# Kernel tuning notes

Measured on AMD Instinct MI355X. Metric: run time of the kernel, lower is better.

## Reference

```python
import jax, jax.numpy as jnp
from jax import lax
import numpy as np

D_MODEL = 1024
BATCH = 8
SEQ = 4096
DEPTH = 4

GRID_W = 64
CTX_LEN = 256
D_MIX = D_MODEL
CONV_W = D_MIX // 4
CONV_GROUPS = 4
CONV_K = 31
GLA_W = D_MIX // 4
GLA_HEADS = 4
GLA_DV = GLA_W // GLA_HEADS
GLA_DK = GLA_DV // 2
GLA_RANK = 16
GLA_GATE_NORM = 16.0
GLA_CHUNK = 64
ATT_W = D_MIX - CONV_W - GLA_W
HEAD_DIM = 64
N_HEADS = ATT_W // HEAD_DIM
N_KV_HEADS = 2
Q_BLOCK = 128
ROPE_BASE = 10000.0
ROT_FREQS = HEAD_DIM // 4
D_FF = 2816
N_MOD = 9
EPS = 1e-6
IN_SIZES = (CONV_W, CONV_W, GLA_HEADS * GLA_DK, GLA_HEADS * GLA_DK, GLA_W, GLA_W,
            GLA_RANK, GLA_RANK, ATT_W, N_KV_HEADS * HEAD_DIM, N_KV_HEADS * HEAD_DIM)
IN_WIDTH = sum(IN_SIZES)


def rms_norm(x, g):
    xf = x.astype(jnp.float32)
    y = xf * lax.rsqrt(jnp.mean(xf * xf, axis=-1, keepdims=True) + EPS)
    return (y * g.astype(jnp.float32)).astype(x.dtype)


def pre(x, mod, j, g):
    return rms_norm(x, g) * (1 + mod[:, :, 3 * j + 1]) + mod[:, :, 3 * j]


def half_ffn(x, mod, j, g, w1, w2):
    gu = pre(x, mod, j, g) @ w1
    a, u = jnp.split(gu, 2, axis=-1)
    return x + 0.5 * mod[:, :, 3 * j + 2] * ((jax.nn.silu(a) * u) @ w2)


def split_proj(p):
    idx = np.cumsum(np.array(IN_SIZES))[:-1].tolist()
    return jnp.split(p, idx, axis=-1)


def conv_module(a, gate, w_dw, b_dw, g, b):
    h = a * jax.nn.sigmoid(gate)
    h = lax.conv_general_dilated(h, w_dw[:, None, :].astype(h.dtype), window_strides=(1,),
                                 padding=[(CONV_K // 2, CONV_K // 2)],
                                 dimension_numbers=('NWC', 'WIO', 'NWC'),
                                 feature_group_count=CONV_W) + b_dw
    B, T, C = h.shape
    hf = h.astype(jnp.float32).reshape(B, T, CONV_GROUPS, C // CONV_GROUPS)
    mu = jnp.mean(hf, axis=-1, keepdims=True)
    var = jnp.mean(jnp.square(hf - mu), axis=-1, keepdims=True)
    hf = ((hf - mu) * lax.rsqrt(var + EPS)).reshape(B, T, C) * g + b
    return jax.nn.silu(hf).astype(a.dtype)


def gla_inputs(p, w_gate, b_gate):
    B, T, _ = p[2].shape
    f = lambda t, d: t.astype(jnp.float32).reshape(B, T, GLA_HEADS, d)
    q = f(p[2], GLA_DK) * (GLA_DK ** -0.5)
    k = f(p[3], GLA_DK)
    v = f(p[4], GLA_DV)
    la_f = f(jax.nn.log_sigmoid(p[6].astype(jnp.float32) @ w_gate[0].astype(jnp.float32)
                                 + b_gate[0].astype(jnp.float32)) / GLA_GATE_NORM, GLA_DK)
    la_b = f(jax.nn.log_sigmoid(p[7].astype(jnp.float32) @ w_gate[1].astype(jnp.float32)
                                 + b_gate[1].astype(jnp.float32)) / GLA_GATE_NORM, GLA_DK)
    return q, k, v, la_f, la_b


def gla_chunked(q, k, v, log_a, s0):
    B, T, H, DK = q.shape
    DV = v.shape[-1]
    C = GLA_CHUNK
    N = T // C
    q = q.reshape(B, N, C, H, DK)
    k = k.reshape(B, N, C, H, DK)
    v = v.reshape(B, N, C, H, DV)
    bcum = jnp.cumsum(log_a.reshape(B, N, C, H, DK), axis=2)
    b_last = bcum[:, :, -1]
    q_e = q * jnp.exp(bcum)
    k_e = k * jnp.exp(-bcum)
    k_end = k * jnp.exp(b_last[:, :, None] - bcum)
    mask = jnp.tril(jnp.ones((C, C), dtype=bool))
    att = jnp.where(mask, jnp.einsum('bnihd,bnjhd->bnhij', q_e, k_e), 0.0)
    o = jnp.einsum('bnhij,bnjhv->bnihv', att, v)
    ds = jnp.einsum('bnjhd,bnjhv->bnhdv', k_end, v)
    decay = jnp.exp(b_last)

    def step(s, inp):
        dec, d = inp
        return dec[..., None] * s + d, s

    s_fin, s_start = lax.scan(step, s0, (jnp.moveaxis(decay, 1, 0), jnp.moveaxis(ds, 1, 0)))
    s_start = jnp.moveaxis(s_start, 0, 1)
    o = o + jnp.einsum('bnihd,bnhdv->bnihv', q_e, s_start)
    return o.reshape(B, T, H, DV), s_fin


def gla_bidir(q, k, v, la_f, la_b, s0_f, s0_b):
    flip = lambda t: jnp.flip(t, axis=1)
    o_f, s_f = gla_chunked(q, k, v, la_f, s0_f)
    o_b, s_b = gla_chunked(flip(q), flip(k), flip(v), flip(la_b), s0_b)
    return o_f + flip(o_b), s_f, s_b


def gla_output(o, r, g):
    B, T = r.shape[:2]
    on = rms_norm(o, g).reshape(B, T, GLA_W)
    return (on * jax.nn.silu(r.astype(jnp.float32))).astype(r.dtype)


def rope2d(x, cos, sin):
    B, T, H, HD = x.shape
    xr = x.reshape(B, T, H, 2, 2, HD // 4)
    x1, x2 = xr[..., 0, :], xr[..., 1, :]
    c, s = cos[:, None], sin[:, None]
    out = jnp.stack([x1 * c - x2 * s, x2 * c + x1 * s], axis=-2)
    return out.reshape(B, T, H, HD).astype(x.dtype)


def group_q(q):
    B, T, H, HD = q.shape
    return (q * (HD ** -0.5)).reshape(B, T, N_KV_HEADS, H // N_KV_HEADS, HD)


def attend(qi, k, v):
    s = jnp.einsum('bqkgd,bskd->bkgqs', qi, k).astype(jnp.float32)
    p = jax.nn.softmax(s, axis=-1).astype(v.dtype)
    return jnp.einsum('bkgqs,bskd->bqkgd', p, v)


def attention_latent(q, k_all, v_all):
    B, S = q.shape[:2]
    nb = S // Q_BLOCK
    qg = group_q(q)
    qb = jnp.moveaxis(qg.reshape(B, nb, Q_BLOCK, *qg.shape[2:]), 1, 0)
    o = lax.map(lambda qi: attend(qi, k_all, v_all), qb)
    return jnp.moveaxis(o, 0, 1).reshape(B, S, ATT_W)


def token_mix(hx, hc, cos, sin, w_in, w_out, w_dw, b_dw, cn_g, cn_b, w_gate, b_gate,
              gla_g, qn_g, kn_g, last):
    B, S, _ = hx.shape
    L = hc.shape[1]
    px = split_proj(hx @ w_in)
    pc = split_proj(hc @ w_in)
    conv_x = conv_module(px[0], px[1], w_dw, b_dw, cn_g, cn_b)
    qx, kx, vx, lfx, lbx = gla_inputs(px, w_gate, b_gate)
    qc, kc, vc, lfc, lbc = gla_inputs(pc, w_gate, b_gate)
    zeros = jnp.zeros((B, GLA_HEADS, GLA_DK, GLA_DV), jnp.float32)
    o_c, s_f, s_b = gla_bidir(qc, kc, vc, lfc, lbc, zeros, zeros)
    o_x, _, _ = gla_bidir(qx, kx, vx, lfx, lbx, s_f, s_b)
    gla_x = gla_output(o_x, px[5], gla_g)
    aqx = rope2d(rms_norm(px[8].reshape(B, S, N_HEADS, HEAD_DIM), qn_g), cos, sin)
    akx = rope2d(rms_norm(px[9].reshape(B, S, N_KV_HEADS, HEAD_DIM), kn_g), cos, sin)
    avx = px[10].reshape(B, S, N_KV_HEADS, HEAD_DIM)
    akc = rms_norm(pc[9].reshape(B, L, N_KV_HEADS, HEAD_DIM), kn_g)
    avc = pc[10].reshape(B, L, N_KV_HEADS, HEAD_DIM)
    k_all = jnp.concatenate([akc, akx], axis=1)
    v_all = jnp.concatenate([avc, avx], axis=1)
    att_x = attention_latent(aqx, k_all, v_all)
    y_x = jnp.concatenate([conv_x, gla_x, att_x], axis=-1) @ w_out
    if last:
        return y_x, None
    conv_c = conv_module(pc[0], pc[1], w_dw, b_dw, cn_g, cn_b)
    gla_c = gla_output(o_c, pc[5], gla_g)
    aqc = rms_norm(pc[8].reshape(B, L, N_HEADS, HEAD_DIM), qn_g)
    att_c = attend(group_q(aqc), akc, avc).reshape(B, L, ATT_W)
    y_c = jnp.concatenate([conv_c, gla_c, att_c], axis=-1) @ w_out
    return y_x, y_c


def layer(x, ctx, mod_x, mod_c, cos, sin, g_norm, w_ffn_in, w_ffn_out, w_in, w_out, w_dw, b_dw,
          cn_g, cn_b, w_gate, b_gate, gla_g, qn_g, kn_g, last):
    x = half_ffn(x, mod_x, 0, g_norm[0], w_ffn_in[0], w_ffn_out[0])
    ctx = half_ffn(ctx, mod_c, 0, g_norm[0], w_ffn_in[0], w_ffn_out[0])
    hx = pre(x, mod_x, 1, g_norm[1])
    hc = pre(ctx, mod_c, 1, g_norm[1])
    y_x, y_c = token_mix(hx, hc, cos, sin, w_in, w_out, w_dw, b_dw, cn_g, cn_b, w_gate, b_gate,
                         gla_g, qn_g, kn_g, last)
    x = x + mod_x[:, :, 5] * y_x
    x = half_ffn(x, mod_x, 2, g_norm[2], w_ffn_in[1], w_ffn_out[1])
    if not last:
        ctx = ctx + mod_c[:, :, 5] * y_c
        ctx = half_ffn(ctx, mod_c, 2, g_norm[2], w_ffn_in[1], w_ffn_out[1])
    return x, ctx


def setup_inputs(seed: int = 0) -> dict:
    key = jax.random.key(seed)
    ks = jax.random.split(key, 20)
    nrm = lambda k, shape, s: jax.random.normal(k, shape, jnp.float32) * s
    D = D_MODEL
    return {
        "x": nrm(ks[0], (BATCH, SEQ, D), 1.0),
        "c": nrm(ks[1], (BATCH, D), 1.0),
        "ctx": nrm(ks[2], (BATCH, CTX_LEN, D), 1.0),
        "c_ctx": nrm(ks[3], (D,), 1.0),
        "w_ada": nrm(ks[4], (DEPTH, D, N_MOD * D), 0.5 * D ** -0.5),
        "b_ada": nrm(ks[5], (DEPTH, N_MOD * D), 0.02),
        "g_norm": 1.0 + nrm(ks[6], (DEPTH, 3, D), 0.02),
        "w_ffn_in": nrm(ks[7], (DEPTH, 2, D, 2 * D_FF), D ** -0.5),
        "w_ffn_out": nrm(ks[8], (DEPTH, 2, D_FF, D), D_FF ** -0.5),
        "w_in": nrm(ks[9], (DEPTH, D, IN_WIDTH), D ** -0.5),
        "w_out": nrm(ks[10], (DEPTH, D_MIX, D), D_MIX ** -0.5),
        "w_dw": nrm(ks[11], (DEPTH, CONV_K, CONV_W), CONV_K ** -0.5),
        "b_dw": nrm(ks[12], (DEPTH, CONV_W), 0.02),
        "conv_norm_g": 1.0 + nrm(ks[13], (DEPTH, CONV_W), 0.02),
        "conv_norm_b": nrm(ks[14], (DEPTH, CONV_W), 0.02),
        "w_gla_gate": nrm(ks[15], (DEPTH, 2, GLA_RANK, GLA_HEADS * GLA_DK), GLA_RANK ** -0.5),
        "b_gla_gate": nrm(ks[16], (DEPTH, 2, GLA_HEADS * GLA_DK), 0.1),
        "gla_norm_g": 1.0 + nrm(ks[17], (DEPTH, GLA_HEADS, GLA_DV), 0.02),
        "q_norm_g": 1.0 + nrm(ks[18], (DEPTH, HEAD_DIM), 0.02),
        "k_norm_g": 1.0 + nrm(ks[19], (DEPTH, HEAD_DIM), 0.02),
    }


def reference(x, c, ctx, c_ctx, w_ada, b_ada, g_norm, w_ffn_in, w_ffn_out, w_in, w_out, w_dw, b_dw,
              conv_norm_g, conv_norm_b, w_gla_gate, b_gla_gate, gla_norm_g, q_norm_g, k_norm_g):
    B, S, D = x.shape
    rows_n = S // GRID_W
    row = jnp.repeat(jnp.arange(rows_n), GRID_W).astype(jnp.float32)
    col = jnp.tile(jnp.arange(GRID_W), rows_n).astype(jnp.float32)
    freqs = ROPE_BASE ** (-jnp.arange(ROT_FREQS, dtype=jnp.float32) / ROT_FREQS)
    ang = jnp.stack([row[:, None] * freqs, col[:, None] * freqs], axis=1)
    cos, sin = jnp.cos(ang), jnp.sin(ang)
    sc = jax.nn.silu(c)
    scc = jax.nn.silu(c_ctx)
    for i in range(DEPTH):
        last = i == DEPTH - 1
        mod_x = (sc @ w_ada[i] + b_ada[i]).reshape(B, 1, N_MOD, D)
        mod_c = (scc @ w_ada[i] + b_ada[i]).reshape(1, 1, N_MOD, D)
        x, ctx = layer(x, ctx, mod_x, mod_c, cos, sin, g_norm[i], w_ffn_in[i], w_ffn_out[i],
                       w_in[i], w_out[i], w_dw[i], b_dw[i], conv_norm_g[i], conv_norm_b[i],
                       w_gla_gate[i], b_gla_gate[i], gla_norm_g[i], q_norm_g[i], k_norm_g[i], last)
    return x
```

## Files before the change

kernel.hip:

```cpp
#include <hip/hip_runtime.h>
#include <hip/hip_cooperative_groups.h>
#include <cstdio>
#include <cstdint>
namespace cg = cooperative_groups;
__device__ __forceinline__ int opaque_tid() { int t = threadIdx.x; asm volatile("" : "+v"(t)); return t; }
namespace pg8 {
#define PG8_LAS __attribute__((address_space(3)))
typedef unsigned short bf16_t;
typedef short bf16x8 __attribute__((ext_vector_type(8)));
typedef float f32x4 __attribute__((ext_vector_type(4)));
typedef unsigned u32x4 __attribute__((ext_vector_type(4)));
constexpr int BM = 256, BK = 64, HALF = 128, HTB = HALF * BK * 2  , STAGE_BYTES = 8 * HTB, NXCD = 8, WGM = 8;

__host__ __device__ __forceinline__ int lds_byte(int r, int c) { const int st = (r >> 4) * 2 + (c >> 5), rr = r & 15, cc = c & 31, ob = rr * 64 + cc * 2; return st * 1024 + (ob ^ (((ob >> 9) & 1) << 5)); }
__host__ __device__ __forceinline__ void stage_rc(int b, int& R, int& C) { const int st = b / 1024, sb = b % 1024, swz = sb ^ (((sb >> 9) & 1) << 5); R = (st >> 1) * 16 + swz / 64; C = (st & 1) * 32 + (swz % 64) / 2; }
__host__ __device__ __forceinline__ int perm32(int rho) { const int n = rho >> 4, i = rho & 15; return 8 * (i >> 2) + 4 * n + (i & 3); }

struct Unit { int pm, pn; };
struct Gemm { const bf16_t* A; const bf16_t* Bt; int M, N, K; };

struct StaticOrder {
    int nM, nN, nwg, G, c;
    __host__ __device__ void init(int M, int N, int G_, int c_) { nM = M / BM; nN = N / BM; nwg = nM * nN; G = G_; c = c_; }
    __host__ __device__ bool next(int i, Unit& u) const {
        const long L = (long)i * G + c; if (L >= nwg) return false;
        int wgid = (int)L; { const int q = nwg / NXCD, r = nwg % NXCD, xcd = wgid % NXCD, off = wgid / NXCD; wgid = (xcd < r ? xcd * (q + 1) : r * (q + 1) + (xcd - r) * q) + off; }
        const int nig = WGM * nN, gid = wgid / nig, fm = gid * WGM, gsz = (nM - fm) < WGM ? (nM - fm) : WGM;
        u.pm = fm + ((wgid % nig) % gsz); u.pn = (wgid % nig) / gsz; return true;
    }
    __device__ __forceinline__ void a_ready(const Unit&) const {}
    __device__ __forceinline__ void done(const Unit&) const {}
};

constexpr int PF_OFF = 132096, PF_SLOT = 2048;
struct PrefOrder : StaticOrder {
    PG8_LAS unsigned char* pf; const float* ssq; const float* sw; int MXr; mutable int cnt;
    __device__ __forceinline__ void a_ready(const Unit& u) const {
        const int t = threadIdx.x, w = __builtin_amdgcn_readfirstlane(t >> 6), lane = t & 63; const int slot = cnt & 1; ++cnt;
        const int rowt = u.pm * BM, bidx = rowt >= MXr ? 8 : (rowt >> 12);
        const float* src = (w < 4) ? ssq + rowt + w * 64 + lane : sw + (size_t)bidx * 5632 + u.pn * BM + (w - 4) * 64 + lane;
        __builtin_amdgcn_global_load_lds((const unsigned*)src, (PG8_LAS unsigned*)(pf + slot * PF_SLOT + w * 256), 4, 0, 0);
    }
};
__device__ __forceinline__ unsigned cvt_pk_bf16(float lo, float hi) { unsigned r; asm volatile("v_cvt_pk_bf16_f32 %0, %1, %2" : "=v"(r) : "v"(lo), "v"(hi)); return r; }
typedef float f32x2 __attribute__((ext_vector_type(2)));
__device__ __forceinline__ float silu_f(float v) { return v * __builtin_amdgcn_rcpf(1.0f + __expf(-v)); }
struct EpiStore {
    static constexpr bool PERM = true, AFTER_DRAIN = false;
    bf16_t* O; int ldc; PG8_LAS unsigned char* pf; mutable int cnt;
    __device__ __forceinline__ void operator()(const f32x4 (&acc)[2][2][4][2], const Unit& u, int wr, int wc, int fr, int fq) const {
        const int rowt = u.pm * BM; PG8_LAS const float* sl = (PG8_LAS const float*)(pf + (cnt & 1) * PF_SLOT); ++cnt;
        const int row0 = rowt + wr * 64 + fr, col0 = u.pn * BM + wc * 32 + 8 * fq;
        f32x4 sv[2][2];
#pragma unroll
        for (int bj = 0; bj < 2; ++bj)
#pragma unroll
            for (int n = 0; n < 2; ++n) sv[bj][n] = *(PG8_LAS const f32x4*)(sl + 256 + wc * 32 + 8 * fq + bj * HALF + 4 * n);
#pragma unroll
        for (int ai = 0; ai < 2; ++ai)
#pragma unroll
            for (int m = 0; m < 4; ++m) { const int row = row0 + ai * HALF + m * 16; bf16_t* rowp = O + (size_t)row * ldc + col0;
                const float rs = __builtin_amdgcn_rsqf(sl[row - rowt] * (1.0f / 1024.0f) + 1e-6f);
#pragma unroll
                for (int bj = 0; bj < 2; ++bj) { const f32x4 v0 = acc[ai][bj][m][0] * rs + sv[bj][0], v1 = acc[ai][bj][m][1] * rs + sv[bj][1];
                    u32x4 w; w.x = cvt_pk_bf16(v0[0], v0[1]); w.y = cvt_pk_bf16(v0[2], v0[3]); w.z = cvt_pk_bf16(v1[0], v1[1]); w.w = cvt_pk_bf16(v1[2], v1[3]);
                    *(u32x4*)(rowp + bj * HALF) = w; } }
    }
// ... 4 lines not shown
    __device__ __forceinline__ void operator()(const f32x4 (&acc)[2][2][4][2], const Unit& u, int wr, int wc, int fr, int fq) const {
        const int rowt = u.pm * BM; PG8_LAS const float* sl = (PG8_LAS const float*)(pf + (cnt & 1) * PF_SLOT); ++cnt;
        const int row0 = rowt + wr * 64 + fr, col0 = u.pn * HALF + wc * 32 + 8 * fq;
        f32x4 sv[2][2];
#pragma unroll
        for (int bj = 0; bj < 2; ++bj)
#pragma unroll
            for (int n = 0; n < 2; ++n) sv[bj][n] = *(PG8_LAS const f32x4*)(sl + 256 + wc * 32 + 8 * fq + bj * HALF + 4 * n);
#pragma unroll
        for (int ai = 0; ai < 2; ++ai)
#pragma unroll
            for (int m = 0; m < 4; ++m) { const int row = row0 + ai * HALF + m * 16; bf16_t* rowp = O + (size_t)row * ldc + col0;
                const float rs = __builtin_amdgcn_rsqf(sl[row - rowt] * (1.0f / 1024.0f) + 1e-6f);
                const f32x4 a0 = acc[ai][0][m][0] * rs + sv[0][0], a1 = acc[ai][0][m][1] * rs + sv[0][1], u0 = acc[ai][1][m][0] * rs + sv[1][0], u1 = acc[ai][1][m][1] * rs + sv[1][1];
                u32x4 w; w.x = cvt_pk_bf16(silu_f(a0[0]) * u0[0], silu_f(a0[1]) * u0[1]); w.y = cvt_pk_bf16(silu_f(a0[2]) * u0[2], silu_f(a0[3]) * u0[3]);
                w.z = cvt_pk_bf16(silu_f(a1[0]) * u1[0], silu_f(a1[1]) * u1[1]); w.w = cvt_pk_bf16(silu_f(a1[2]) * u1[2], silu_f(a1[3]) * u1[3]);
                *(u32x4*)rowp = w; }
    }
};
typedef _Float16 h16x8 __attribute__((ext_vector_type(8)));
typedef float f32x8 __attribute__((ext_vector_type(8)));
struct EpiRes {
    static constexpr bool PERM = true, AFTER_DRAIN = false;
    const float* srcX; const float* srcC; float* outF; _Float16* XR; int srcf32, dstf32; const float* gate; float coef; int MXr;
    bf16_t* XSp; float* ssq; const float* gn; const float* scn; int doxs;
    __device__ __forceinline__ void operator()(const f32x4 (&acc)[2][2][4][2], const Unit& u, int wr, int wc, int fr, int fq) const {
        const int rowt = u.pm * BM; const bool isc = rowt >= MXr; const bool XS = doxs != 0;
        const int bidx = isc ? 8 : (rowt >> 12);
        const char* src = (const char*)(isc ? srcC + (size_t)(rowt - MXr) * 1024 : srcX + (size_t)rowt * 1024);
        char* outb = (char*)(outF + (size_t)rowt * 1024);
        char* xrb = (char*)(XR + (size_t)rowt * 1024);
        char* xsb = (char*)(XSp + (size_t)rowt * 1024); float* sqb = ssq + rowt;
        const int col0 = u.pn * BM + wc * 32 + 8 * fq;
        const float* g = gate + (size_t)bidx * 9216 + col0;
        const unsigned lo = (unsigned)((wr * 64 + fr) * 1024 + col0);
        float ss[2][4];
#pragma unroll
        for (int ai = 0; ai < 2; ++ai)
#pragma unroll
            for (int m = 0; m < 4; ++m) ss[ai][m] = 0.f;
#pragma unroll
        for (int bj = 0; bj < 2; ++bj) {
            f32x4 gv[2], gs[2];
#pragma unroll
            for (int n = 0; n < 2; ++n) { gv[n] = *(const f32x4*)(g + bj * HALF + 4 * n) * coef;
                if (XS) gs[n] = *(const f32x4*)(gn + col0 + bj * HALF + 4 * n) * (*(const f32x4*)(scn + (size_t)bidx * 9216 + col0 + bj * HALF + 4 * n) + 1.0f); }
#pragma unroll
            for (int ai = 0; ai < 2; ++ai)
#pragma unroll
                for (int m = 0; m < 4; ++m) { const unsigned eo = lo + (unsigned)((ai * HALF + m * 16) * 1024 + bj * HALF); f32x4 xv[2];
                    if (srcf32) { xv[0] = *(const f32x4*)(src + eo * 4u); xv[1] = *(const f32x4*)(src + eo * 4u + 16u); }
                    else { const f32x8 t = __builtin_convertvector(*(const h16x8*)(xrb + eo * 2u), f32x8); xv[0] = (f32x4){t[0], t[1], t[2], t[3]}; xv[1] = (f32x4){t[4], t[5], t[6], t[7]}; }
                    xv[0] += gv[0] * acc[ai][bj][m][0]; xv[1] += gv[1] * acc[ai][bj][m][1];
                    if (dstf32) { *(f32x4*)(outb + eo * 4u) = xv[0]; *(f32x4*)(outb + eo * 4u + 16u) = xv[1]; }
                    else { const f32x8 t = {xv[0][0], xv[0][1], xv[0][2], xv[0][3], xv[1][0], xv[1][1], xv[1][2], xv[1][3]}; *(h16x8*)(xrb + eo * 2u) = __builtin_convertvector(t, h16x8); }
                    if (XS) { ss[ai][m] += (xv[0][0] * xv[0][0] + xv[0][1] * xv[0][1]) + (xv[0][2] * xv[0][2] + xv[0][3] * xv[0][3]) + (xv[1][0] * xv[1][0] + xv[1][1] * xv[1][1]) + (xv[1][2] * xv[1][2] + xv[1][3] * xv[1][3]);
                        const f32x4 y0 = xv[0] * gs[0], y1 = xv[1] * gs[1];
                        u32x4 w; w.x = cvt_pk_bf16(y0[0], y0[1]); w.y = cvt_pk_bf16(y0[2], y0[3]); w.z = cvt_pk_bf16(y1[0], y1[1]); w.w = cvt_pk_bf16(y1[2], y1[3]);
                        *(u32x4*)(xsb + eo * 2u) = w; } }
        }
        if (XS) {
#pragma unroll
            for (int ai = 0; ai < 2; ++ai)
#pragma unroll
                for (int m = 0; m < 4; ++m) { float t = ss[ai][m];
                    t += __int_as_float(__builtin_amdgcn_ds_swizzle(__float_as_int(t), 0x1f | (16 << 10)));
                    auto rr = __builtin_amdgcn_permlane32_swap(__float_as_uint(t), __float_as_uint(t), false, false);
                    t = __uint_as_float(rr[0]) + __uint_as_float(rr[1]);
                    if (fq == 0) atomicAdd(sqb + (unsigned)(wr * 64 + fr + ai * HALF + m * 16), t); } }
    }
};
template <class Epi, class Sched, bool ALIGN_EPI = false, bool SP2 = false>
__device__ __forceinline__ void gemm_phase(PG8_LAS unsigned char* lds, const Gemm g, const Sched& S, const Epi& E) {
    const int tid = opaque_tid(), wid = __builtin_amdgcn_readfirstlane(tid >> 6), lane = tid & 63, wr = wid >> 2, wc = wid & 3, fr = lane & 15, fq = lane >> 4;
    const int K = g.K, nt = K / BK;
// ... 426 lines not shown
        for (int o = tid; o < 576; o += 512) { const int r = o >> 6, ln = o & 63; float s = 0.f;
#pragma unroll
            for (int w = 0; w < 8; ++w) s += red[(w * 9 + r) * 64 + ln];
            MOD[(size_t)(l * 9 + r) * 9216 + n0 + ln] = s + a->in[I_BADA][l * 9216 + n0 + ln]; }
        __syncthreads();
    }
}
__device__ __forceinline__ void phase1(KA a, LDSP unsigned char* lds, int tid, int lane, int wave, int bid, int G) {
    const float* MOD = (const float*)(a->ws + WS_MOD); bf16_t* XN = (bf16_t*)(a->ws + WS_XN); float* SSQ = (float*)(a->ws + WS_SSQ); float* SW = (float*)(a->ws + WS_SW);
    const float* g = a->in[I_GNORM];
    for (int m = bid * 8 + wave; m < MALL; m += G * 8) {
        const bool isc = m >= MX;
        const float* xr = isc ? a->in[I_CTX] + (size_t)(m - MX) * DM : a->in[I_X] + (size_t)m * DM;
        const float* md = MOD + (size_t)(isc ? 8 : (m >> 12)) * 9216;
        f32x4 v[4]; float ss = 0.f;
#pragma unroll
        for (int q = 0; q < 4; ++q) { v[q] = ((const f32x4*)xr)[lane + 64 * q]; ss += (v[q].x * v[q].x + v[q].y * v[q].y) + (v[q].z * v[q].z + v[q].w * v[q].w); }
        ss = wave_sum(ss);
        if (lane == 0) SSQ[m] = ss;
#pragma unroll
        for (int q = 0; q < 4; ++q) { const int col = 4 * lane + 256 * q;
            const f32x4 y = v[q] * *(const f32x4*)(g + col) * (*(const f32x4*)(md + 1024 + col) + 1.0f);
            u32x2 o; o.x = pk2(y.x, y.y); o.y = pk2(y.z, y.w);
            *(u32x2*)(XN + (size_t)m * DM + col) = o; }
    }
    LDSP float* SH = (LDSP float*)lds;
    constexpr int RPL = 2 * DFF + INWP + 2 * DFF;
#pragma unroll 1
    for (int l = 0; l < DEPTH; ++l) {
        __syncthreads();
        for (int i = tid; i < 27 * 256; i += 512) { const int v = i >> 8, j = v / 9, bi = v % 9, c4 = (i & 255) * 4; *(LDSP f32x4*)(SH + v * 1024 + c4) = *(const f32x4*)(MOD + (size_t)(l * 9 + bi) * 9216 + (3 * j) * 1024 + c4); }
        __syncthreads();
        const bf16_t* w0b = (const bf16_t*)(a->ws + WS_W1T) + (size_t)(l * 2) * W1T_SZ; const bf16_t* w1b = (const bf16_t*)(a->ws + WS_WINT) + (size_t)l * WINT_SZ; const bf16_t* w2b = (const bf16_t*)(a->ws + WS_W1T) + (size_t)(l * 2 + 1) * W1T_SZ;
#define SW_ROWPTR(rr) ((rr) < 2 * DFF ? w0b + (size_t)(rr) * DM : ((rr) < 2 * DFF + INWP ? w1b + (size_t)((rr) - 2 * DFF) * DM : w2b + (size_t)((rr) - 2 * DFF - INWP) * DM))
        u32x4 nx0 = {0u, 0u, 0u, 0u}, nx1 = {0u, 0u, 0u, 0u};
        { const int r0 = bid * 8 + wave; if (r0 < RPL) { const bf16_t* p = SW_ROWPTR(r0); nx0 = *(const u32x4*)(p + lane * 8); nx1 = *(const u32x4*)(p + 512 + lane * 8); } }
#pragma unroll 1
        for (int r = bid * 8 + wave; r < RPL; r += G * 8) {
            float w0[8], w1[8]; unpack8(nx0, w0); unpack8(nx1, w1);
            { const int rn = r + G * 8; if (rn < RPL) { const bf16_t* p = SW_ROWPTR(rn); nx0 = *(const u32x4*)(p + lane * 8); nx1 = *(const u32x4*)(p + 512 + lane * 8); } }
            const int j = r < 2 * DFF ? 0 : (r < 2 * DFF + INWP ? 1 : 2), rj = r - (j == 0 ? 0 : (j == 1 ? 2 * DFF : 2 * DFF + INWP));
#pragma unroll
            for (int bi = 0; bi < 9; ++bi) { LDSP const float* sh = SH + (j * 9 + bi) * 1024 + lane * 8;
                const f32x4 s0 = *(LDSP const f32x4*)(sh), s1 = *(LDSP const f32x4*)(sh + 4), s2 = *(LDSP const f32x4*)(sh + 512), s3 = *(LDSP const f32x4*)(sh + 516);
                float d = (w0[0] * s0.x + w0[1] * s0.y) + (w0[2] * s0.z + w0[3] * s0.w) + (w0[4] * s1.x + w0[5] * s1.y) + (w0[6] * s1.z + w0[7] * s1.w)
                        + (w1[0] * s2.x + w1[1] * s2.y) + (w1[2] * s2.z + w1[3] * s2.w) + (w1[4] * s3.x + w1[5] * s3.y) + (w1[6] * s3.z + w1[7] * s3.w);
                d = wave_sum(d);
// ... 160 lines not shown
    { const int i = (tid & 255) >> 2, part = tid & 3;
        float x[8]; unpack8(R.qk, x);
        if (tid < 256) {
            if (G3) {
#pragma unroll
                for (int e = 0; e < 8; ++e) Qf[i * 33 + part * 8 + e] = x[e]; }
            unpack8(R.gt, x);
#pragma unroll
            for (int e = 0; e < 8; ++e) (part < 2 ? GF : GBk)[i * 16 + (part & 1) * 8 + e] = x[e];
        } else {
#pragma unroll
            for (int e = 0; e < 8; ++e) Kf[i * 33 + part * 8 + e] = x[e]; } }
    { const int j = tid >> 3, part = tid & 7; const u32x4 r = R.vv;
        const unsigned w[4] = {r.x, r.y, r.z, r.w};
#pragma unroll
        for (int e = 0; e < 8; ++e) *(LDSP bf16_t*)(B + GB_VT + ((part * 8 + e) * VTP + j) * 2) = (bf16_t)((e & 1) ? (w[e >> 1] >> 16) : (w[e >> 1] & 0xffffu)); }
    if (G3) {
#pragma unroll
        for (int dir = 0; dir < 2; ++dir) { const int d = tid >> 4, v4 = (tid & 15) * 4; const f32x4 sv = R.s0[dir];
            st_bf16(B, GB_S0T + dir * 4096 + ((v4 + 0) * 32 + d) * 2, sv.x); st_bf16(B, GB_S0T + dir * 4096 + ((v4 + 1) * 32 + d) * 2, sv.y);
            st_bf16(B, GB_S0T + dir * 4096 + ((v4 + 2) * 32 + d) * 2, sv.z); st_bf16(B, GB_S0T + dir * 4096 + ((v4 + 3) * 32 + d) * 2, sv.w); } }
    __syncthreads();
    const int dir = tid >> 8, seg = (tid >> 5) & 7, d = tid & 31;
    float p[8];
    { LDSP const float* Wg = (LDSP const float*)(B + GB_WG) + (dir * 16) * 128 + h * 32 + d; const float bg = ((LDSP const float*)(B + GB_BG))[dir * 128 + h * 32 + d];
        float wc[16];
#pragma unroll
        for (int r = 0; r < 16; ++r) wc[r] = Wg[r * 128];
        LDSP const float* gs = dir ? GBk : GF; float run = 0.f;
#pragma unroll
        for (int r = 0; r < 8; ++r) { const int i = dir ? 63 - (seg * 8 + r) : seg * 8 + r; float z = bg;
#pragma unroll
            for (int q = 0; q < 16; ++q) z += gs[i * 16 + q] * wc[q];
            const float ls = fminf(z, 0.f) - __logf(1.0f + __expf(-fabsf(z)));
            run += ls * (1.0f / 16.0f); p[r] = run; }
        ((LDSP float*)(B + GB_TOT))[(dir * 8 + seg) * 32 + d] = run; }
    __syncthreads();
    float off = 0.f, bl = 0.f;
#pragma unroll
    for (int sg = 0; sg < 8; ++sg) { const float t = ((LDSP const float*)(B + GB_TOT))[(dir * 8 + sg) * 32 + d]; bl += t; off += (sg < seg) ? t : 0.f; }
#pragma unroll
    for (int r = 0; r < 8; ++r) { const int i = dir ? 63 - (seg * 8 + r) : seg * 8 + r; const float bc = p[r] + off;
        if (G3) { st_bf16(B, GB_QE + dir * 4096 + (i * 32 + d) * 2, Qf[i * 33 + d] * 0.17677669529663687f * __expf(bc)); st_bf16(B, GB_KE + dir * 4096 + (i * 32 + d) * 2, Kf[i * 33 + d] * __expf(-bc)); }
        else st_bf16(B, GB_KENDT + dir * (32 * KTP * 2) + (d * KTP + i) * 2, Kf[i * 33 + d] * __expf(bl - bc)); }
    if (!G3 && seg == 0) ((float*)(a->ws + WS_GDEC))[(((size_t)(b * 2 + dir) * NCH + c) * 4 + h) * 32 + d] = __expf(bl);
    __syncthreads();
}
__device__ __forceinline__ void gla_g1_phase(KA a, LDSP unsigned char* lds, int l, int tid, int bid, int G) {
    float* DS = (float*)(a->ws + WS_GDS);
    const int lane = tid & 63, w = tid >> 6, fr = lane & 15, fq = lane >> 4;
    for (int i = tid; i < 2 * 16 * 128; i += 512) ((LDSP float*)(lds + GB_WG))[i] = a->in[I_WGG][(size_t)l * 2 * 16 * 128 + i];
    if (tid < 256) ((LDSP float*)(lds + GB_BG))[tid] = a->in[I_BGG][l * 256 + tid];
    __syncthreads();
    GlaRegs R, Rn;
    if (bid < BATCH * NCH * 4) gla_issue<false>(a, Rn, nullptr, (bid >> 2) / NCH, (bid >> 2) % NCH, bid & 3, tid);
    for (int it = bid; it < BATCH * NCH * 4; it += G) {
        const int h = it & 3, c = (it >> 2) % NCH, b = (it >> 2) / NCH;
        R = Rn;
        { const int itn = it + G; if (itn < BATCH * NCH * 4) gla_issue<false>(a, Rn, nullptr, (itn >> 2) / NCH, (itn >> 2) % NCH, itn & 3, tid); }
        gla_stage<false>(a, lds, R, l, b, c, h, tid);
        const int dir = w >> 2, dt = (w >> 1) & 1;
        const size_t ci = ((size_t)(b * 2 + dir) * NCH + c) * 4 + h;
        gbf16x8 af[2];
#pragma unroll
        for (int sx = 0; sx < 2; ++sx) af[sx] = *(LDSP const gbf16x8*)(lds + GB_KENDT + dir * (32 * KTP * 2) + ((dt * 16 + fr) * KTP + sx * 32 + fq * 8) * 2);
#pragma unroll
        for (int t = 0; t < 2; ++t) { const int vt = (w & 1) * 2 + t; f32x4 acc = {0.f, 0.f, 0.f, 0.f};
// ... 50 lines not shown
#pragma unroll
                for (int sx = 0; sx < 2; ++sx) { const gbf16x8 af = *(LDSP const gbf16x8*)(lds + GB_ATT + dir * (64 * ATP * 2) + ((it_ * 16 + fr) * ATP + sx * 32 + fq * 8) * 2);
                    const gbf16x8 bf = *(LDSP const gbf16x8*)(lds + GB_VT + ((vt * 16 + fr) * VTP + sx * 32 + fq * 8) * 2);
                    acc = __builtin_amdgcn_mfma_f32_16x16x32_bf16(af, bf, acc, 0, 0, 0); }
                const gbf16x8 sf = *(LDSP const gbf16x8*)(lds + GB_S0T + dir * 4096 + ((vt * 16 + fr) * 32 + fq * 8) * 2);
                acc = __builtin_amdgcn_mfma_f32_16x16x32_bf16(qf[dir], sf, acc, 0, 0, 0); }
#pragma unroll
            for (int r = 0; r < 4; ++r) ((LDSP float*)(lds + GB_O))[(it_ * 16 + fq * 4 + r) * OP_ + vt * 16 + fr] = acc[r]; }
        __syncthreads();
        { const int i = tid >> 3, vg = tid & 7;
            const f32x4 o0 = *(LDSP const f32x4*)(lds + GB_O + (i * OP_ + vg * 8) * 4), o1 = *(LDSP const f32x4*)(lds + GB_O + (i * OP_ + vg * 8 + 4) * 4);
            float ss = (o0.x * o0.x + o0.y * o0.y) + (o0.z * o0.z + o0.w * o0.w) + (o1.x * o1.x + o1.y * o1.y) + (o1.z * o1.z + o1.w * o1.w);
            ss += swz_xor<1>(ss); ss += swz_xor<2>(ss); ss += swz_xor<4>(ss);
            const float rstd = 1.0f / sqrtf(ss * (1.0f / 64.0f) + EPS);
            const int row = gla_row(b, c, i);
            const float gg[8] = {R.gg[0].x, R.gg[0].y, R.gg[0].z, R.gg[0].w, R.gg[1].x, R.gg[1].y, R.gg[1].z, R.gg[1].w};
            float r[8]; unpack8(R.rg, r);
            float y[8] = {o0.x, o0.y, o0.z, o0.w, o1.x, o1.y, o1.z, o1.w};
#pragma unroll
            for (int e = 0; e < 8; ++e) y[e] = y[e] * rstd * gg[e] * (r[e] * sigm(r[e]));
            *(u32x4*)(CAT + (size_t)row * DM + 256 + h * 64 + vg * 8) = pack8(y); }
    }
}
__device__ __forceinline__ void ctx_gemm_res(KA a, LDSP unsigned char* lds, const bf16_t* A, const bf16_t* Bt, int K, bool srcf32, const float* gate, float coef,
                                             _Float16* XR, bf16_t* XS, float* ssq, const float* gn, const float* scn, int tid, int bid, int G) {
    const int lane = tid & 63, w = tid >> 6, wm = w >> 1, wn = w & 1, fr = lane & 15, fq = lane >> 4;
    LDSP unsigned char* As = lds; LDSP unsigned char* Bs = lds + 18432; LDSP float* Cs = (LDSP float*)(lds + 32768);
    const int nk = K / 64, lr = tid >> 3, lc = (tid & 7) * 8;
    for (int u = bid; u < 256; u += G) {
        int tm = u >> 4, tn = u & 15;
        if (G == 256) { const int x = u & 7, sl = u >> 3; tm = (x & 3) * 4 + (sl >> 3); tn = (x >> 2) * 8 + (sl & 7); }
        const size_t row0 = (size_t)MX + tm * 128; const int col0 = tn * 64;
        const bf16_t* ap0 = A + (row0 + lr) * K + lc; const bf16_t* ap1 = ap0 + (size_t)64 * K; const bf16_t* bp = Bt + (size_t)(col0 + lr) * K + lc;
        u32x4 ra0[4], ra1[4], rb[4];
#pragma unroll
        for (int q = 0; q < 4; ++q) { ra0[q] = *(const u32x4*)(ap0 + q * 64); ra1[q] = *(const u32x4*)(ap1 + q * 64); rb[q] = *(const u32x4*)(bp + q * 64); }
        f32x4 acc[2][2];
#pragma unroll
        for (int mt = 0; mt < 2; ++mt)
#pragma unroll
            for (int nt = 0; nt < 2; ++nt) acc[mt][nt] = (f32x4){0.f, 0.f, 0.f, 0.f};
#pragma unroll 1
        for (int kt = 0; kt < nk; kt += 4) {
#pragma unroll
            for (int q = 0; q < 4; ++q) {
                *(LDSP u32x4*)(As + (lr * 72 + lc) * 2) = ra0[q]; *(LDSP u32x4*)(As + ((64 + lr) * 72 + lc) * 2) = ra1[q]; *(LDSP u32x4*)(Bs + (lr * 72 + lc) * 2) = rb[q];
                __syncthreads();
                if (kt + q + 4 < nk) { ra0[q] = *(const u32x4*)(ap0 + (kt + q + 4) * 64); ra1[q] = *(const u32x4*)(ap1 + (kt + q + 4) * 64); rb[q] = *(const u32x4*)(bp + (kt + q + 4) * 64); }
#pragma unroll
                for (int ks = 0; ks < 2; ++ks) { gbf16x8 af[2], bf[2];
#pragma unroll
                    for (int mt = 0; mt < 2; ++mt) af[mt] = *(LDSP const gbf16x8*)(As + ((wm * 32 + mt * 16 + fr) * 72 + ks * 32 + fq * 8) * 2);
#pragma unroll
                    for (int nt = 0; nt < 2; ++nt) bf[nt] = *(LDSP const gbf16x8*)(Bs + ((wn * 32 + nt * 16 + fr) * 72 + ks * 32 + fq * 8) * 2);
#pragma unroll
                    for (int mt = 0; mt < 2; ++mt)
#pragma unroll
                        for (int nt = 0; nt < 2; ++nt) acc[mt][nt] = __builtin_amdgcn_mfma_f32_16x16x32_bf16(af[mt], bf[nt], acc[mt][nt], 0, 0, 0); }
                __syncthreads();
            }
        }
#pragma unroll
        for (int mt = 0; mt < 2; ++mt)
#pragma unroll
            for (int nt = 0; nt < 2; ++nt)
#pragma unroll
                for (int r = 0; r < 4; ++r) Cs[(wm * 32 + mt * 16 + fq * 4 + r) * 68 + wn * 32 + nt * 16 + fr] = acc[mt][nt][r];
        __syncthreads();
        { const int rl = tid >> 2, cs = (tid & 3) * 16; const size_t grow = row0 + rl; const int gc = col0 + cs;
            float x[16];
            if (srcf32) { const float* sp_ = a->in[I_CTX] + (grow - MX) * 1024 + gc;
#pragma unroll
                for (int q = 0; q < 4; ++q) { const f32x4 t = *(const f32x4*)(sp_ + 4 * q); x[4 * q] = t.x; x[4 * q + 1] = t.y; x[4 * q + 2] = t.z; x[4 * q + 3] = t.w; } }
            else {
#pragma unroll
                for (int q = 0; q < 2; ++q) { const pg8::f32x8 t = __builtin_convertvector(*(const pg8::h16x8*)(XR + grow * 1024 + gc + 8 * q), pg8::f32x8);
#pragma unroll
                    for (int e = 0; e < 8; ++e) x[8 * q + e] = t[e]; } }
            const float* g = gate + (size_t)8 * 9216 + gc; const float* gnp = gn + gc; const float* scp = scn + (size_t)8 * 9216 + gc;
            float ss = 0.f, y[16];
#pragma unroll
            for (int q = 0; q < 4; ++q) { const f32x4 gv = *(const f32x4*)(g + 4 * q), cv = *(LDSP const f32x4*)(Cs + rl * 68 + cs + 4 * q), gg = *(const f32x4*)(gnp + 4 * q), sc = *(const f32x4*)(scp + 4 * q);
#pragma unroll
                for (int e = 0; e < 4; ++e) { const float xv = x[4 * q + e] + coef * gv[e] * cv[e]; x[4 * q + e] = xv; ss += xv * xv; y[4 * q + e] = xv * gg[e] * (sc[e] + 1.0f); } }
#pragma unroll
            for (int q = 0; q < 2; ++q) { const pg8::f32x8 t = {x[8 * q], x[8 * q + 1], x[8 * q + 2], x[8 * q + 3], x[8 * q + 4], x[8 * q + 5], x[8 * q + 6], x[8 * q + 7]};
                *(pg8::h16x8*)(XR + grow * 1024 + gc + 8 * q) = __builtin_convertvector(t, pg8::h16x8);
                u32x4 wv; wv.x = pk2(y[8 * q], y[8 * q + 1]); wv.y = pk2(y[8 * q + 2], y[8 * q + 3]); wv.z = pk2(y[8 * q + 4], y[8 * q + 5]); wv.w = pk2(y[8 * q + 6], y[8 * q + 7]);
                *(u32x4*)(XS + grow * 1024 + gc + 8 * q) = wv; }
            ss += swz_xor<1>(ss); ss += swz_xor<2>(ss);
            if ((tid & 3) == 0) atomicAdd(ssq + grow, ss); }
        __syncthreads();
    }
}
__device__ __forceinline__ void attn_phase(KA a, unsigned char* lds, bool last, int bid, int G) {
    using abf = attn_body::bf16;
    const abf* Q = (const abf*)(a->ws + WS_Q); const abf* Kb = (const abf*)(a->ws + WS_K); const abf* Vb = (const abf*)(a->ws + WS_V); abf* CAT = (abf*)a->out;
// ... 97 lines not shown
        int G = gridDim.x, bid = blockIdx.x; asm volatile("" : "+s"(G), "+s"(bid));
        if (ph == 0) { phase0(a, lds, tid, lane, wave, bid, G); }
        else if (ph == 1) { phase1(a, lds, tid, lane, wave, bid, G); }
        else {
            const int l = (ph - 2) / NPH_LAYER, sp = (ph - 2) % NPH_LAYER; const bool last = (l == DEPTH - 1);
            const bool first = (l == 0 && sp <= 1);
            const float* srcX = first ? a->in[I_X] : a->out; const float* srcC = first ? a->in[I_CTX] : CTXR;
            const int Mtail = last ? MX : MALL;
            const float* SSQ = (const float*)(ws + WS_SSQ); const float* SW = (const float*)(ws + WS_SW);
            switch (sp) {
            case 0: case 7: { const int f = (sp == 0) ? 0 : 1, j = (sp == 0) ? 0 : 2; const int M = (sp == 0) ? MALL : Mtail;
                pg8::Gemm g{XN, (const bf16_t*)(ws + WS_W1T) + (size_t)(l * 2 + f) * W1T_SZ, M, 2 * DFF, DM}; pg8::PrefOrder S; S.init(M, 2 * DFF, G, bid);
                S.pf = lds + pg8::PF_OFF; S.ssq = SSQ + (size_t)(l * 3 + j) * MALL; S.sw = SW + (size_t)(l * 3 + j) * 9 * SWN; S.MXr = MX; S.cnt = 0;
                pg8::EpiSwiGLU E{HP, DFF, lds + pg8::PF_OFF, 0};
                pg8::gemm_phase<pg8::EpiSwiGLU, pg8::PrefOrder, true, true>(lds, g, S, E); } break;
            case 1: case 6: case 8: {
                const bf16_t* A; const bf16_t* Bt; int K, M, j; float coef;
                if (sp == 1) { A = HP; Bt = (const bf16_t*)(ws + WS_W2T) + (size_t)(l * 2 + 0) * W2T_SZ; K = DFF; M = MALL; j = 0; coef = 0.5f; }
                else if (sp == 6) { A = CAT; Bt = (const bf16_t*)(ws + WS_WOT) + (size_t)l * WOT_SZ; K = DM; M = Mtail; j = 1; coef = 1.0f; }
                else { A = HP; Bt = (const bf16_t*)(ws + WS_W2T) + (size_t)(l * 2 + 1) * W2T_SZ; K = DFF; M = Mtail; j = 2; coef = 0.5f; }
                const int ln = (j == 2) ? l + 1 : l, jn = (j == 2) ? 0 : j + 1;
                const bool has_next = ln < DEPTH; const int nidx = has_next ? (ln * 3 + jn) : 0;
                pg8::Gemm g{A, Bt, MX, DM, K}; pg8::StaticOrder S; S.init(MX, DM, G, bid);
                pg8::EpiRes E{a->in[I_X], a->in[I_CTX], a->out, XR, first ? 1 : 0, (last && sp == 8) ? 1 : 0, MOD + (size_t)l * 9 * 9216 + (3 * j + 2) * 1024, coef, MX,
                              XN, (float*)(ws + WS_SSQ) + (size_t)nidx * MALL, a->in[I_GNORM] + (size_t)nidx * DM, MOD + (size_t)(nidx / 3) * 9 * 9216 + (3 * jn + 1) * 1024, has_next ? 1 : 0};
                pg8::gemm_phase<pg8::EpiRes, pg8::StaticOrder, true, true>(lds, g, S, E);
                if (M == MALL) ctx_gemm_res(a, lds, A, Bt, K, first, MOD + (size_t)l * 9 * 9216 + (3 * j + 2) * 1024, coef, XR, XN, (float*)(ws + WS_SSQ) + (size_t)nidx * MALL,
                                            a->in[I_GNORM] + (size_t)nidx * DM, MOD + (size_t)(nidx / 3) * 9 * 9216 + (3 * jn + 1) * 1024, tid, bid, G); } break;
            case 2: { pg8::Gemm g{XN, (const bf16_t*)(ws + WS_WINT) + (size_t)l * WINT_SZ, MALL, INWP, DM}; pg8::PrefOrder S; S.init(MALL, INWP, G, bid);
                S.pf = lds + pg8::PF_OFF; S.ssq = SSQ + (size_t)(l * 3 + 1) * MALL; S.sw = SW + (size_t)(l * 3 + 1) * 9 * SWN; S.MXr = MX; S.cnt = 0;
                pg8::EpiStore E{HP, INWP, lds + pg8::PF_OFF, 0};
                pg8::gemm_phase<pg8::EpiStore, pg8::PrefOrder, true, true>(lds, g, S, E); } break;
            case 3: prep_phase(a, lds, l, tid, lane, wave, bid, G); gla_g1_phase(a, lds, l, tid, bid, G); break;
            case 4: gla_g2_phase(a, tid, bid, G); conv_phase(a, lds, l, last, tid, lane, bid, G); break;
            case 5: attn_phase(a, (unsigned char*)lds, last, bid, G); gla_g3_phase(a, lds, l, last, tid, bid, G); break;
            default: break;
            }
        }
        if (ph + 1 < ph_hi) {
            unsigned* barw = (unsigned*)(ws + WS_CTL);
            if (ph == ph_lo) {
                if (bid == 0) for (int i = tid; i < XCD_BAR_WORDS; i += 512) __hip_atomic_store(barw + i, 0u, __ATOMIC_RELAXED, __HIP_MEMORY_SCOPE_AGENT);
                cg::this_grid().sync();
                (void)xcd_barrier_post(barw, xst);
            } else { XcdBarrier xb; xb.bar = barw; xb.x = xb_xcc_id(); xb.st = xst; xcd_barrier(xb); }
        }
    }
}

#ifndef MK_MULTI
// ... 27 lines not shown
```

Measured before the change: 8.285 ms.

## Stage fp16 residual copy in prologue, batch residual loads, restructure GLA gate loop

The prologue norm pass now also writes an fp16 copy of the input activations into the CAT workspace. The residual epilogues then always read the fp16 XR stream instead of branching to the fp32 inputs on the first layer, and the srcf32 paths are removed. The residual epilogue issues all eight 16-byte XR loads per column block before the math, to expose memory-level parallelism. The GLA cumulative-gate loop now uses vectorised LDS loads with split accumulators and hoists Q/K reads ahead of the stores. The bf16 pack goes through a compiler convert instead of inline asm. This depends on CAT being read as XR on the first layer, which the visible code does not clearly establish, and the batched loads raise register pressure.

```diff
diff --git a/kernel.hip b/kernel.hip
--- a/kernel.hip
+++ b/kernel.hip
@@ -42,7 +42,8 @@
         __builtin_amdgcn_global_load_lds((const unsigned*)src, (PG8_LAS unsigned*)(pf + slot * PF_SLOT + w * 256), 4, 0, 0);
     }
 };
-__device__ __forceinline__ unsigned cvt_pk_bf16(float lo, float hi) { unsigned r; asm volatile("v_cvt_pk_bf16_f32 %0, %1, %2" : "=v"(r) : "v"(lo), "v"(hi)); return r; }
+typedef float cvt_f32x2_t __attribute__((ext_vector_type(2))); typedef __bf16 cvt_bf16x2_t __attribute__((ext_vector_type(2)));
+__device__ __forceinline__ unsigned cvt_pk_bf16(float lo, float hi) { const cvt_f32x2_t v = {lo, hi}; const cvt_bf16x2_t b = __builtin_convertvector(v, cvt_bf16x2_t); return __builtin_bit_cast(unsigned, b); }
 typedef float f32x2 __attribute__((ext_vector_type(2)));
 __device__ __forceinline__ float silu_f(float v) { return v * __builtin_amdgcn_rcpf(1.0f + __expf(-v)); }
 struct EpiStore {
@@ -93,12 +94,11 @@
 typedef float f32x8 __attribute__((ext_vector_type(8)));
 struct EpiRes {
     static constexpr bool PERM = true, AFTER_DRAIN = false;
-    const float* srcX; const float* srcC; float* outF; _Float16* XR; int srcf32, dstf32; const float* gate; float coef; int MXr;
+    float* outF; _Float16* XR; int dstf32; const float* gate; float coef; int MXr;
     bf16_t* XSp; float* ssq; const float* gn; const float* scn; int doxs;
     __device__ __forceinline__ void operator()(const f32x4 (&acc)[2][2][4][2], const Unit& u, int wr, int wc, int fr, int fq) const {
         const int rowt = u.pm * BM; const bool isc = rowt >= MXr; const bool XS = doxs != 0;
         const int bidx = isc ? 8 : (rowt >> 12);
-        const char* src = (const char*)(isc ? srcC + (size_t)(rowt - MXr) * 1024 : srcX + (size_t)rowt * 1024);
         char* outb = (char*)(outF + (size_t)rowt * 1024);
         char* xrb = (char*)(XR + (size_t)rowt * 1024);
         char* xsb = (char*)(XSp + (size_t)rowt * 1024); float* sqb = ssq + rowt;
@@ -112,6 +112,11 @@
             for (int m = 0; m < 4; ++m) ss[ai][m] = 0.f;
 #pragma unroll
         for (int bj = 0; bj < 2; ++bj) {
+            u32x4 xin[2][4];
+#pragma unroll
+            for (int ai = 0; ai < 2; ++ai)
+#pragma unroll
+                for (int m = 0; m < 4; ++m) xin[ai][m] = *(const u32x4*)(xrb + (lo + (unsigned)((ai * HALF + m * 16) * 1024 + bj * HALF)) * 2u);
             f32x4 gv[2], gs[2];
 #pragma unroll
             for (int n = 0; n < 2; ++n) { gv[n] = *(const f32x4*)(g + bj * HALF + 4 * n) * coef;
@@ -120,8 +125,7 @@
             for (int ai = 0; ai < 2; ++ai)
 #pragma unroll
                 for (int m = 0; m < 4; ++m) { const unsigned eo = lo + (unsigned)((ai * HALF + m * 16) * 1024 + bj * HALF); f32x4 xv[2];
-                    if (srcf32) { xv[0] = *(const f32x4*)(src + eo * 4u); xv[1] = *(const f32x4*)(src + eo * 4u + 16u); }
-                    else { const f32x8 t = __builtin_convertvector(*(const h16x8*)(xrb + eo * 2u), f32x8); xv[0] = (f32x4){t[0], t[1], t[2], t[3]}; xv[1] = (f32x4){t[4], t[5], t[6], t[7]}; }
+                    { const f32x8 t = __builtin_convertvector(__builtin_bit_cast(h16x8, xin[ai][m]), f32x8); xv[0] = (f32x4){t[0], t[1], t[2], t[3]}; xv[1] = (f32x4){t[4], t[5], t[6], t[7]}; }
                     xv[0] += gv[0] * acc[ai][bj][m][0]; xv[1] += gv[1] * acc[ai][bj][m][1];
                     if (dstf32) { *(f32x4*)(outb + eo * 4u) = xv[0]; *(f32x4*)(outb + eo * 4u + 16u) = xv[1]; }
                     else { const f32x8 t = {xv[0][0], xv[0][1], xv[0][2], xv[0][3], xv[1][0], xv[1][1], xv[1][2], xv[1][3]}; *(h16x8*)(xrb + eo * 2u) = __builtin_convertvector(t, h16x8); }
@@ -594,7 +598,9 @@
         for (int q = 0; q < 4; ++q) { const int col = 4 * lane + 256 * q;
             const f32x4 y = v[q] * *(const f32x4*)(g + col) * (*(const f32x4*)(md + 1024 + col) + 1.0f);
             u32x2 o; o.x = pk2(y.x, y.y); o.y = pk2(y.z, y.w);
-            *(u32x2*)(XN + (size_t)m * DM + col) = o; }
+            *(u32x2*)(XN + (size_t)m * DM + col) = o;
+            typedef _Float16 h16x4 __attribute__((ext_vector_type(4)));
+            *(h16x4*)((_Float16*)(a->ws + WS_CAT) + (size_t)m * DM + col) = __builtin_convertvector(v[q], h16x4); }
     }
     LDSP float* SH = (LDSP float*)lds;
     constexpr int RPL = 2 * DFF + INWP + 2 * DFF;
@@ -801,27 +807,43 @@
             st_bf16(B, GB_S0T + dir * 4096 + ((v4 + 2) * 32 + d) * 2, sv.z); st_bf16(B, GB_S0T + dir * 4096 + ((v4 + 3) * 32 + d) * 2, sv.w); } }
     __syncthreads();
     const int dir = tid >> 8, seg = (tid >> 5) & 7, d = tid & 31;
-    float p[8];
+    float p[8], qv[8], kv[8];
     { LDSP const float* Wg = (LDSP const float*)(B + GB_WG) + (dir * 16) * 128 + h * 32 + d; const float bg = ((LDSP const float*)(B + GB_BG))[dir * 128 + h * 32 + d];
         float wc[16];
 #pragma unroll
         for (int r = 0; r < 16; ++r) wc[r] = Wg[r * 128];
-        LDSP const float* gs = dir ? GBk : GF; float run = 0.f;
-#pragma unroll
-        for (int r = 0; r < 8; ++r) { const int i = dir ? 63 - (seg * 8 + r) : seg * 8 + r; float z = bg;
-#pragma unroll
-            for (int q = 0; q < 16; ++q) z += gs[i * 16 + q] * wc[q];
-            const float ls = fminf(z, 0.f) - __logf(1.0f + __expf(-fabsf(z)));
-            run += ls * (1.0f / 16.0f); p[r] = run; }
+        LDSP const float* gs = dir ? GBk : GF;
+#pragma unroll
+        for (int r = 0; r < 8; ++r) { const int i = dir ? 63 - (seg * 8 + r) : seg * 8 + r; kv[r] = Kf[i * 33 + d]; qv[r] = G3 ? Qf[i * 33 + d] : 0.f; }
+        float run = 0.f;
+#pragma unroll
+        for (int hb = 0; hb < 2; ++hb) {
+            f32x4 gq[4][4];
+#pragma unroll
+            for (int r = 0; r < 4; ++r) { const int i = dir ? 63 - (seg * 8 + hb * 4 + r) : seg * 8 + hb * 4 + r;
+#pragma unroll
+                for (int q = 0; q < 4; ++q) gq[r][q] = *(LDSP const f32x4*)(gs + i * 16 + 4 * q); }
+#pragma unroll
+            for (int r = 0; r < 4; ++r) { float z0 = bg, z1 = 0.f, z2 = 0.f, z3 = 0.f;
+#pragma unroll
+                for (int q = 0; q < 4; ++q) { z0 += gq[r][q].x * wc[4 * q]; z1 += gq[r][q].y * wc[4 * q + 1]; z2 += gq[r][q].z * wc[4 * q + 2]; z3 += gq[r][q].w * wc[4 * q + 3]; }
+                const float z = (z0 + z1) + (z2 + z3);
+                const float ls = fminf(z, 0.f) - __logf(1.0f + __expf(-fabsf(z)));
+                run += ls * (1.0f / 16.0f); p[hb * 4 + r] = run; } }
         ((LDSP float*)(B + GB_TOT))[(dir * 8 + seg) * 32 + d] = run; }
     __syncthreads();
     float off = 0.f, bl = 0.f;
 #pragma unroll
     for (int sg = 0; sg < 8; ++sg) { const float t = ((LDSP const float*)(B + GB_TOT))[(dir * 8 + sg) * 32 + d]; bl += t; off += (sg < seg) ? t : 0.f; }
-#pragma unroll
-    for (int r = 0; r < 8; ++r) { const int i = dir ? 63 - (seg * 8 + r) : seg * 8 + r; const float bc = p[r] + off;
-        if (G3) { st_bf16(B, GB_QE + dir * 4096 + (i * 32 + d) * 2, Qf[i * 33 + d] * 0.17677669529663687f * __expf(bc)); st_bf16(B, GB_KE + dir * 4096 + (i * 32 + d) * 2, Kf[i * 33 + d] * __expf(-bc)); }
-        else st_bf16(B, GB_KENDT + dir * (32 * KTP * 2) + (d * KTP + i) * 2, Kf[i * 33 + d] * __expf(bl - bc)); }
+    float o1[8], o2[8];
+#pragma unroll
+    for (int r = 0; r < 8; ++r) { const float bc = p[r] + off;
+        if (G3) { o1[r] = qv[r] * 0.17677669529663687f * __expf(bc); o2[r] = kv[r] * __expf(-bc); }
+        else { o1[r] = kv[r] * __expf(bl - bc); o2[r] = 0.f; } }
+#pragma unroll
+    for (int r = 0; r < 8; ++r) { const int i = dir ? 63 - (seg * 8 + r) : seg * 8 + r;
+        if (G3) { st_bf16(B, GB_QE + dir * 4096 + (i * 32 + d) * 2, o1[r]); st_bf16(B, GB_KE + dir * 4096 + (i * 32 + d) * 2, o2[r]); }
+        else st_bf16(B, GB_KENDT + dir * (32 * KTP * 2) + (d * KTP + i) * 2, o1[r]); }
     if (!G3 && seg == 0) ((float*)(a->ws + WS_GDEC))[(((size_t)(b * 2 + dir) * NCH + c) * 4 + h) * 32 + d] = __expf(bl);
     __syncthreads();
 }
@@ -918,7 +940,7 @@
             *(u32x4*)(CAT + (size_t)row * DM + 256 + h * 64 + vg * 8) = pack8(y); }
     }
 }
-__device__ __forceinline__ void ctx_gemm_res(KA a, LDSP unsigned char* lds, const bf16_t* A, const bf16_t* Bt, int K, bool srcf32, const float* gate, float coef,
+__device__ __forceinline__ void ctx_gemm_res(KA a, LDSP unsigned char* lds, const bf16_t* A, const bf16_t* Bt, int K, const float* gate, float coef,
                                              _Float16* XR, bf16_t* XS, float* ssq, const float* gn, const float* scn, int tid, int bid, int G) {
     const int lane = tid & 63, w = tid >> 6, wm = w >> 1, wn = w & 1, fr = lane & 15, fq = lane >> 4;
     LDSP unsigned char* As = lds; LDSP unsigned char* Bs = lds + 18432; LDSP float* Cs = (LDSP float*)(lds + 32768);
@@ -965,10 +987,7 @@
         __syncthreads();
         { const int rl = tid >> 2, cs = (tid & 3) * 16; const size_t grow = row0 + rl; const int gc = col0 + cs;
             float x[16];
-            if (srcf32) { const float* sp_ = a->in[I_CTX] + (grow - MX) * 1024 + gc;
-#pragma unroll
-                for (int q = 0; q < 4; ++q) { const f32x4 t = *(const f32x4*)(sp_ + 4 * q); x[4 * q] = t.x; x[4 * q + 1] = t.y; x[4 * q + 2] = t.z; x[4 * q + 3] = t.w; } }
-            else {
+            {
 #pragma unroll
                 for (int q = 0; q < 2; ++q) { const pg8::f32x8 t = __builtin_convertvector(*(const pg8::h16x8*)(XR + grow * 1024 + gc + 8 * q), pg8::f32x8);
 #pragma unroll
@@ -1112,10 +1131,10 @@
                 const int ln = (j == 2) ? l + 1 : l, jn = (j == 2) ? 0 : j + 1;
                 const bool has_next = ln < DEPTH; const int nidx = has_next ? (ln * 3 + jn) : 0;
                 pg8::Gemm g{A, Bt, MX, DM, K}; pg8::StaticOrder S; S.init(MX, DM, G, bid);
-                pg8::EpiRes E{a->in[I_X], a->in[I_CTX], a->out, XR, first ? 1 : 0, (last && sp == 8) ? 1 : 0, MOD + (size_t)l * 9 * 9216 + (3 * j + 2) * 1024, coef, MX,
+                pg8::EpiRes E{a->out, XR, (last && sp == 8) ? 1 : 0, MOD + (size_t)l * 9 * 9216 + (3 * j + 2) * 1024, coef, MX,
                               XN, (float*)(ws + WS_SSQ) + (size_t)nidx * MALL, a->in[I_GNORM] + (size_t)nidx * DM, MOD + (size_t)(nidx / 3) * 9 * 9216 + (3 * jn + 1) * 1024, has_next ? 1 : 0};
                 pg8::gemm_phase<pg8::EpiRes, pg8::StaticOrder, true, true>(lds, g, S, E);
-                if (M == MALL) ctx_gemm_res(a, lds, A, Bt, K, first, MOD + (size_t)l * 9 * 9216 + (3 * j + 2) * 1024, coef, XR, XN, (float*)(ws + WS_SSQ) + (size_t)nidx * MALL,
+                if (M == MALL) ctx_gemm_res(a, lds, A, Bt, K, MOD + (size_t)l * 9 * 9216 + (3 * j + 2) * 1024, coef, XR, XN, (float*)(ws + WS_SSQ) + (size_t)nidx * MALL,
                                             a->in[I_GNORM] + (size_t)nidx * DM, MOD + (size_t)(nidx / 3) * 9 * 9216 + (3 * jn + 1) * 1024, tid, bid, G); } break;
             case 2: { pg8::Gemm g{XN, (const bf16_t*)(ws + WS_WINT) + (size_t)l * WINT_SZ, MALL, INWP, DM}; pg8::PrefOrder S; S.init(MALL, INWP, G, bid);
                 S.pf = lds + pg8::PF_OFF; S.ssq = SSQ + (size_t)(l * 3 + 1) * MALL; S.sw = SW + (size_t)(l * 3 + 1) * 9 * SWN; S.MXr = MX; S.cnt = 0;
```

Result: no change. 8.157 ms (-1.5%).
